# Performance work log

Measured on AMD Instinct MI355X. Metric: run time of the kernel, lower is better.

The kernel has to match this reference:

```python
import jax, jax.numpy as jnp
from jax import lax

D_MODEL = 1024
BATCH = 4
SEQ = 4096
DEPTH = 4

N_MEM = 256
MIX_HALF = D_MODEL // 2
A_HEADS = 4
A_HEAD_DIM = MIX_HALF // A_HEADS
DILATED_GROUPS = ((128, 1), (512, 4), (2048, 16))
PAD_MULTIPLE = 2048
RG_WIDTH = MIX_HALF
RG_BLOCKS = 4
RG_BLOCK_DIM = RG_WIDTH // RG_BLOCKS
RG_C = 8.0
CONV_WIDTH = 4
POOL_WINDOWS = (2, 4, 8, 16)
POOL_GROUP_DIM = D_MODEL // len(POOL_WINDOWS)
XA_HEADS = 4
XA_HEAD_DIM = D_MODEL // XA_HEADS
D_FF = 4 * D_MODEL
IN_COLS = 3 * MIX_HALF + 2 * RG_WIDTH
N_EVEN = (DEPTH + 1) // 2
N_ODD = DEPTH // 2
EPS = 1e-6


def rms_norm(x, g):
    xf = x.astype(jnp.float32)
    y = xf * lax.rsqrt(jnp.mean(xf * xf, axis=-1, keepdims=True) + EPS)
    return (y * g.astype(jnp.float32)).astype(x.dtype)


def dilated_window_attn(q, k, v, window, dilation):
    B, S, H, C = q.shape
    L = window // dilation
    nb = S // window

    def split(t):
        return t.reshape(B, nb, L, dilation, H, C)

    def with_prev(t):
        prev = jnp.pad(t, ((0, 0), (1, 0), (0, 0), (0, 0), (0, 0), (0, 0)))[:, :-1]
        return jnp.concatenate([prev, t], axis=2)

    qb = split(q)
    kc = with_prev(split(k))
    vc = with_prev(split(v))
    s = jnp.einsum('bnqrhc,bnkrhc->bnrhqk', qb, kc).astype(jnp.float32) * (C ** -0.5)
    qi = jnp.arange(L)[:, None]
    kj = jnp.arange(2 * L)[None, :]
    dist = qi + L - kj
    band = (dist >= 0) & (dist <= L)
    first = (jnp.arange(nb) == 0)[:, None, None]
    mask = band[None] & (jnp.logical_not(first) | (kj >= L)[None])
    s = jnp.where(mask[None, :, None, None], s, -jnp.inf)
    m = jnp.max(s, axis=-1, keepdims=True)
    p = jnp.exp(s - m)
    den = jnp.sum(p, axis=-1)
    o = jnp.einsum('bnrhqk,bnkrhc->bnqrhc', p, vc.astype(jnp.float32))
    den_t = den.transpose(0, 1, 4, 2, 3)
    o = o / den_t[..., None]
    lse = m[..., 0].transpose(0, 1, 4, 2, 3) + jnp.log(den_t)
    return o.reshape(B, S, H, C), lse.reshape(B, S, H)


def mixer_attn_rglru(h, w_in, q_g, k_g, conv_w, conv_b, ga_w, ga_b, gx_w, gx_b, lam, w_out):
    B, S, _ = h.shape
    proj = h @ w_in
    q, k, v, xr, gate = jnp.split(
        proj, [MIX_HALF, 2 * MIX_HALF, 3 * MIX_HALF, 3 * MIX_HALF + RG_WIDTH], axis=-1)

    q = rms_norm(q.reshape(B, S, A_HEADS, A_HEAD_DIM), q_g)
    k = rms_norm(k.reshape(B, S, A_HEADS, A_HEAD_DIM), k_g)
    v = v.reshape(B, S, A_HEADS, A_HEAD_DIM)
    Sp = -(-S // PAD_MULTIPLE) * PAD_MULTIPLE
    pad = ((0, 0), (0, Sp - S), (0, 0), (0, 0))
    qp, kp, vp = jnp.pad(q, pad), jnp.pad(k, pad), jnp.pad(v, pad)
    outs, lses = [], []
    for window, dilation in DILATED_GROUPS:
        o_g, lse_g = dilated_window_attn(qp, kp, vp, window, dilation)
        outs.append(o_g)
        lses.append(lse_g)
    wts = jax.nn.softmax(jnp.stack(lses), axis=0)
    o_a = jnp.sum(wts[..., None] * jnp.stack(outs), axis=0)[:, :S]
    o_a = o_a.reshape(B, S, MIX_HALF).astype(h.dtype)

    xpad = jnp.pad(xr, ((0, 0), (CONV_WIDTH - 1, 0), (0, 0)))
    xc = conv_b + sum(xpad[:, j:j + S] * conv_w[j] for j in range(CONV_WIDTH))
    xb = xc.reshape(B, S, RG_BLOCKS, RG_BLOCK_DIM)
    r = jax.nn.sigmoid(jnp.einsum('bsgc,gcd->bsgd', xb, ga_w).reshape(B, S, RG_WIDTH) + ga_b)
    i = jax.nn.sigmoid(jnp.einsum('bsgc,gcd->bsgd', xb, gx_w).reshape(B, S, RG_WIDTH) + gx_b)
    log_a = -RG_C * r.astype(jnp.float32) * jax.nn.softplus(-lam.astype(jnp.float32))
    a = jnp.exp(log_a)
    u = jnp.sqrt(-jnp.expm1(2.0 * log_a)) * (i * xc).astype(jnp.float32)

    def combine(e1, e2):
        a1, b1 = e1
        a2, b2 = e2
        return a1 * a2, a2 * b1 + b2

    _, hs = lax.associative_scan(combine, (a, u), axis=1)
    y_b = hs.astype(h.dtype) * jax.nn.gelu(gate)

    return jnp.concatenate([o_a, y_b], axis=-1) @ w_out


def pool_mixer(h, pool_w, scale):
    B, S, D = h.shape
    hf = h.astype(jnp.float32)
    cs = jnp.pad(jnp.cumsum(hf, axis=1), ((0, 0), (1, 0), (0, 0)))
    t = jnp.arange(S)
    diffs = []
    for g, w in enumerate(POOL_WINDOWS):
        sl = slice(g * POOL_GROUP_DIM, (g + 1) * POOL_GROUP_DIM)
        lo = jnp.maximum(t + 1 - w, 0)
        window_sum = cs[:, 1:, sl] - cs[:, lo, sl]
        count = jnp.minimum(t + 1, w).astype(jnp.float32)[None, :, None]
        diffs.append(window_sum / count - hf[..., sl])
    d = jnp.stack(diffs, axis=2)
    out = jnp.einsum('bsgc,gcd->bsgd', d, pool_w.astype(jnp.float32)).reshape(B, S, D)
    return (out * scale.astype(jnp.float32)).astype(h.dtype)


def memory_xattn(h, mem_n, w_q, w_kv, q_g, k_g, w_o):
    B, S, D = h.shape
    M = mem_n.shape[1]
    q = rms_norm((h @ w_q).reshape(B, S, XA_HEADS, XA_HEAD_DIM), q_g)
    k, v = jnp.split(mem_n @ w_kv, 2, axis=-1)
    k = rms_norm(k.reshape(B, M, XA_HEADS, XA_HEAD_DIM), k_g)
    v = v.reshape(B, M, XA_HEADS, XA_HEAD_DIM)
    s = jnp.einsum('bshc,bmhc->bhsm', q, k).astype(jnp.float32) * (XA_HEAD_DIM ** -0.5)
    p = jax.nn.softmax(s, axis=-1)
    o = jnp.einsum('bhsm,bmhc->bshc', p, v.astype(jnp.float32)).astype(h.dtype)
    return o.reshape(B, S, D) @ w_o


def sq_relu_mlp(h, w1, w2):
    return jnp.square(jax.nn.relu(h @ w1)) @ w2


def setup_inputs(seed: int = 0) -> dict:
    key = jax.random.key(seed)
    ks = jax.random.split(key, 26)
    f32 = jnp.float32

    def nrm(k, shape, fan_in):
        return jax.random.normal(k, shape, f32) * fan_in ** -0.5

    def gain(k, shape):
        return 1.0 + 0.02 * jax.random.normal(k, shape, f32)

    def bias(k, shape):
        return 0.02 * jax.random.normal(k, shape, f32)

    u = jax.random.uniform(ks[15], (N_EVEN, RG_WIDTH), f32, minval=0.9, maxval=0.999)
    s = u ** (1.0 / RG_C)
    lam = jnp.log(s) - jnp.log1p(-s)
    return {
        'x': jax.random.normal(ks[0], (BATCH, SEQ, D_MODEL), f32),
        'mem': jax.random.normal(ks[1], (BATCH, N_MEM, D_MODEL), f32),
        'mem_norm_g': gain(ks[2], (D_MODEL,)),
        'mix_norm_g': gain(ks[3], (DEPTH, D_MODEL)),
        'xattn_norm_g': gain(ks[4], (DEPTH, D_MODEL)),
        'mlp_norm_g': gain(ks[5], (DEPTH, D_MODEL)),
        'ev_w_in': nrm(ks[6], (N_EVEN, D_MODEL, IN_COLS), D_MODEL),
        'ev_q_norm_g': gain(ks[7], (N_EVEN, A_HEAD_DIM)),
        'ev_k_norm_g': gain(ks[8], (N_EVEN, A_HEAD_DIM)),
        'ev_conv_w': nrm(ks[9], (N_EVEN, CONV_WIDTH, RG_WIDTH), CONV_WIDTH),
        'ev_conv_b': bias(ks[10], (N_EVEN, RG_WIDTH)),
        'ev_gate_a_w': nrm(ks[11], (N_EVEN, RG_BLOCKS, RG_BLOCK_DIM, RG_BLOCK_DIM), RG_BLOCK_DIM),
        'ev_gate_a_b': bias(ks[12], (N_EVEN, RG_WIDTH)),
        'ev_gate_x_w': nrm(ks[13], (N_EVEN, RG_BLOCKS, RG_BLOCK_DIM, RG_BLOCK_DIM), RG_BLOCK_DIM),
        'ev_gate_x_b': bias(ks[14], (N_EVEN, RG_WIDTH)),
        'ev_lambda': lam,
        'ev_w_out': nrm(ks[16], (N_EVEN, 2 * MIX_HALF, D_MODEL), 2 * MIX_HALF),
        'od_pool_w': nrm(ks[17], (N_ODD, len(POOL_WINDOWS), POOL_GROUP_DIM, POOL_GROUP_DIM), POOL_GROUP_DIM),
        'od_scale': 0.5 + 0.05 * jax.random.normal(ks[18], (N_ODD, D_MODEL), f32),
        'xa_w_q': nrm(ks[19], (DEPTH, D_MODEL, D_MODEL), D_MODEL),
        'xa_w_kv': nrm(ks[20], (DEPTH, D_MODEL, 2 * D_MODEL), D_MODEL),
        'xa_q_norm_g': gain(ks[21], (DEPTH, XA_HEAD_DIM)),
        'xa_k_norm_g': gain(ks[22], (DEPTH, XA_HEAD_DIM)),
        'xa_w_o': nrm(ks[23], (DEPTH, D_MODEL, D_MODEL), D_MODEL),
        'mlp_w1': nrm(ks[24], (DEPTH, D_MODEL, D_FF), D_MODEL),
        'mlp_w2': nrm(ks[25], (DEPTH, D_FF, D_MODEL), D_FF),
    }


def reference(x, mem, mem_norm_g, mix_norm_g, xattn_norm_g, mlp_norm_g,
              ev_w_in, ev_q_norm_g, ev_k_norm_g, ev_conv_w, ev_conv_b,
              ev_gate_a_w, ev_gate_a_b, ev_gate_x_w, ev_gate_x_b, ev_lambda, ev_w_out,
              od_pool_w, od_scale,
              xa_w_q, xa_w_kv, xa_q_norm_g, xa_k_norm_g, xa_w_o,
              mlp_w1, mlp_w2):
    mem_n = rms_norm(mem, mem_norm_g)
    for l in range(DEPTH):
        h = rms_norm(x, mix_norm_g[l])
        if l % 2 == 0:
            e = l // 2
            x = x + mixer_attn_rglru(h, ev_w_in[e], ev_q_norm_g[e], ev_k_norm_g[e],
                                     ev_conv_w[e], ev_conv_b[e], ev_gate_a_w[e], ev_gate_a_b[e],
                                     ev_gate_x_w[e], ev_gate_x_b[e], ev_lambda[e], ev_w_out[e])
        else:
            o = l // 2
            x = x + pool_mixer(h, od_pool_w[o], od_scale[o])
        x = x + memory_xattn(rms_norm(x, xattn_norm_g[l]), mem_n, xa_w_q[l], xa_w_kv[l],
                             xa_q_norm_g[l], xa_k_norm_g[l], xa_w_o[l])
        x = x + sq_relu_mlp(rms_norm(x, mlp_norm_g[l]), mlp_w1[l], mlp_w2[l])
    return x
```

## Files before the change

### kernel.hip

```cpp
#include <hip/hip_runtime.h>
#include <cstdio>
#include <cstdint>

#ifndef MK_N_LAUNCHES
#define MK_N_LAUNCHES 1
#endif

namespace pg8 {
#define PG8_LAS __attribute__((address_space(3)))
typedef unsigned short bf16_t;
typedef short bf16x8 __attribute__((ext_vector_type(8)));
typedef float f32x4 __attribute__((ext_vector_type(4)));
typedef float f32x2 __attribute__((ext_vector_type(2)));
typedef unsigned u32x4 __attribute__((ext_vector_type(4)));
typedef unsigned u32x2 __attribute__((ext_vector_type(2)));
constexpr int BM = 256, BK = 64, HALF = 128, HTB = HALF * BK * 2, STAGE_BYTES = 8 * HTB, NXCD = 8, WGM = 8;

__host__ __device__ __forceinline__ int lds_byte(int r, int c) { const int st = (r >> 4) * 2 + (c >> 5), rr = r & 15, cc = c & 31, ob = rr * 64 + cc * 2; return st * 1024 + (ob ^ (((ob >> 9) & 1) << 5)); }
__host__ __device__ __forceinline__ void stage_rc(int b, int& R, int& C) { const int st = b / 1024, sb = b % 1024, swz = sb ^ (((sb >> 9) & 1) << 5); R = (st >> 1) * 16 + swz / 64; C = (st & 1) * 32 + (swz % 64) / 2; }
__host__ __device__ __forceinline__ int perm32(int rho) { const int n = rho >> 4, i = rho & 15; return 8 * (i >> 2) + 4 * n + (i & 3); }

struct Unit { int pm, pn; };
struct Gemm { const bf16_t* A; const bf16_t* Bt; int lda, ldb, K; int a_pm_mask, a_pn_cols; long b_pn_elems; int b_pm_shift; long b_batch_elems; };

struct StaticOrder {
    int nM, nN, nwg, G, c;
    __host__ __device__ void init(int nM_, int nN_, int G_, int c_) { nM = nM_; nN = nN_; nwg = nM * nN; G = G_; c = c_; }
    __host__ __device__ bool next(int i, Unit& u) const {
        const long L = (long)i * G + c; if (L >= nwg) return false;
        int wgid = (int)L; { const int q = nwg / NXCD, r = nwg % NXCD, xcd = wgid % NXCD, off = wgid / NXCD; wgid = (xcd < r ? xcd * (q + 1) : r * (q + 1) + (xcd - r) * q) + off; }
        const int nig = WGM * nN, gid = wgid / nig, fm = gid * WGM, gsz = (nM - fm) < WGM ? (nM - fm) : WGM;
        u.pm = fm + ((wgid % nig) % gsz); u.pn = (wgid % nig) / gsz; return true;
    }
};

__device__ __forceinline__ unsigned cvt_pk_bf16(float lo, float hi) { unsigned r; asm volatile("v_cvt_pk_bf16_f32 %0, %1, %2" : "=v"(r) : "v"(lo), "v"(hi)); return r; }

constexpr float EPS = 1e-6f;
template <int MODE> struct EpiBf16 {
    static constexpr bool PERM = true;
// ... 216 lines not shown
        unsigned* bar = b.bar;
        __builtin_amdgcn_s_waitcnt(0);
        unsigned nloc = b.st[0], nx = b.st[1];
        if (nloc == 0u) { xcd_barrier_complete(bar, b.x, nloc, nx); b.st[0] = nloc; b.st[1] = nx; }
        const unsigned old = xb_add(&bar[XB_XSUB(b.x)], 1u);
        const unsigned gen = old / nloc;
        if (old + 1u == (gen + 1u) * nloc) {
            __builtin_amdgcn_fence(__ATOMIC_RELEASE, "agent");
            asm volatile("s_waitcnt vmcnt(0)" ::: "memory");
            const unsigned og = xb_add(&bar[XB_TOP], 1u);
            const unsigned tg = og / nx;
            if (og + 1u == (tg + 1u) * nx) xb_add(&bar[XB_TOPGEN], 1u);
            else XB_SPIN(xb_ld(&bar[XB_TOPGEN]) == tg, bar);
            __builtin_amdgcn_fence(__ATOMIC_ACQUIRE, "agent");
            xb_add(&bar[XB_XGEN(b.x)], 1u);
            asm volatile("s_waitcnt vmcnt(0)" ::: "memory");
        } else {
            XB_SPIN(xb_ld(&bar[XB_XGEN(b.x)]) == gen, bar);
            __builtin_amdgcn_fence(__ATOMIC_ACQUIRE, "agent");
            asm volatile("s_waitcnt vmcnt(0)" ::: "memory");
        }
    }
    __syncthreads();
}

__device__ __forceinline__ float wave_sum(float v) {
#pragma unroll
    for (int o = 1; o < 64; o <<= 1) v += __shfl_xor(v, o);
    return v;
}

__device__ __forceinline__ void p0_transpose_item(const float* W, int K, int N, bf16* WT, const float* gain, LAS float* scr, int item, int lane) {
    const int nblk = N / 32, kb = item / nblk, nb = item % nblk, k0 = 64 * kb, n0 = 32 * nb;
#pragma unroll 8
    for (int i = 0; i < 32; ++i) { const int kk = 2 * i + (lane >> 5); float v = W[(size_t)(k0 + kk) * N + n0 + (lane & 31)]; if (gain) v *= gain[k0 + kk]; scr[kk * 33 + (lane & 31)] = v; }
    LDS_WAIT(); asm volatile("" ::: "memory");
    const int c = lane & 7;
#pragma unroll
    for (int j = 0; j < 4; ++j) { const int n = (lane >> 3) + 8 * j; const LAS float* s = scr + (8 * c) * 33 + n;
        v4u o; o.x = pk2(s[0 * 33], s[1 * 33]); o.y = pk2(s[2 * 33], s[3 * 33]); o.z = pk2(s[4 * 33], s[5 * 33]); o.w = pk2(s[6 * 33], s[7 * 33]);
        *(GAS v4u*)(WT + (size_t)(n0 + n) * K + k0 + 8 * c) = o; }
    LDS_WAIT(); asm volatile("" ::: "memory");
}

struct Ptrs {
    const float* in[26]; float* out; unsigned char* ws;
};

struct Args { Ptrs p; int ph_lo, ph_hi; };
__device__ __forceinline__ const float* ld_in(const Args& a, int i) { asm volatile("" : "+s"(i)); return a.p.in[i]; }
__device__ __forceinline__ float* ld_out(const Args& a) { int i = 0; asm volatile("" : "+s"(i)); return (&a.p.out)[i]; }
__device__ __forceinline__ unsigned char* ld_ws(const Args& a) { int i = 0; asm volatile("" : "+s"(i)); return (&a.p.ws)[i]; }
#define INP(i) ld_in(args, (i))
#define OUTP() ld_out(args)
__device__ __forceinline__ void p0_prologue(const Args& args, LAS unsigned char* lds, int gw, int NGW, int wave) {
    int tid_ = threadIdx.x; asm volatile("" : "+v"(tid_)); const int lane = tid_ & 63;
    LAS float* scr = (LAS float*)(lds + wave * 16384);
    unsigned char* ws = ld_ws(args);
    constexpr int I_WIN = 16 * 80, I_SQ = 16 * 32, I_G = 2 * 4, I_POOL = 4 * 8, I_KV = 16 * 64, I_W1 = 16 * 128, I_W2 = 64 * 32;
    constexpr int NITEMS = 2 * I_WIN + 2 * I_SQ + 16 * I_G + 8 * I_POOL + 4 * I_SQ + 4 * I_KV + 4 * I_SQ + 4 * I_W1 + 4 * I_W2;
    for (int it = gw; it < NITEMS; it += NGW) {
        int r = it;
        if (r < 4 * I_W1) { const int l = r / I_W1; p0_transpose_item(INP(24) + (size_t)l * D * FF, D, FF, (bf16*)(ws + WS_W1) + (size_t)l * FF * D, INP(5) + l * D, scr, r % I_W1, lane); continue; } r -= 4 * I_W1;
        if (r < 4 * I_W2) { const int l = r / I_W2; p0_transpose_item(INP(25) + (size_t)l * FF * D, FF, D, (bf16*)(ws + WS_W2) + (size_t)l * D * FF, nullptr, scr, r % I_W2, lane); continue; } r -= 4 * I_W2;
        if (r < 4 * I_KV) { const int l = r / I_KV; p0_transpose_item(INP(20) + (size_t)l * D * 2048, D, 2048, (bf16*)(ws + WS_WKV) + (size_t)l * 2048 * D, nullptr, scr, r % I_KV, lane); continue; } r -= 4 * I_KV;
        if (r < 2 * I_WIN) { const int e = r / I_WIN; p0_transpose_item(INP(6) + (size_t)e * D * INC, D, INC, (bf16*)(ws + WS_WIN) + (size_t)e * INC * D, INP(3) + (2 * e) * D, scr, r % I_WIN, lane); continue; } r -= 2 * I_WIN;
        if (r < 2 * I_SQ) { const int e = r / I_SQ; p0_transpose_item(INP(16) + (size_t)e * D * D, D, D, (bf16*)(ws + WS_WOUT) + (size_t)e * D * D, nullptr, scr, r % I_SQ, lane); continue; } r -= 2 * I_SQ;
// ... 101 lines not shown
    float dsum = 0.f; const bool first = (n == 0);
#pragma unroll
    for (int t = 0; t < 9; ++t)
#pragma unroll
        for (int e = 0; e < 4; ++e) { const int kk = 4 * G + e; bool ok = true;
            if (t == 0) ok = kk >= q; if (t == 8) ok = kk <= q; if (first && (w + t) < 8) ok = false;
            const float p = ok ? __builtin_amdgcn_exp2f(s[t][e]) : 0.f; s[t][e] = p; dsum += p; }
    dsum += __shfl_xor(dsum, 16); dsum += __shfl_xor(dsum, 32);
    f32x4 o[8];
#pragma unroll
    for (int nt = 0; nt < 8; ++nt) o[nt] = (f32x4){0.f, 0.f, 0.f, 0.f};
    const int q4 = q >> 2, pp = q & 3;
#pragma unroll
    for (int si = 0; si < 5; ++si) {
        v4u pw; pw.x = pk2(s[2 * si][0], s[2 * si][1]); pw.y = pk2(s[2 * si][2], s[2 * si][3]);
        if (si < 4) { pw.z = pk2(s[2 * si + 1][0], s[2 * si + 1][1]); pw.w = pk2(s[2 * si + 1][2], s[2 * si + 1][3]); } else { pw.z = 0u; pw.w = 0u; }
        const bf16x8 Pf = __builtin_bit_cast(bf16x8, pw);
        const int key0 = 16 * (w + 2 * si) + 4 * G + q4, key1 = (si < 4) ? key0 + 16 : key0;
        const int sw0 = (key0 & 7) << 1, sw1 = (key1 & 7) << 1;
#pragma unroll
        for (int nt = 0; nt < 8; ++nt) { const int chunk = 2 * nt + (pp >> 1);
            const s16x4 v0 = __builtin_bit_cast(s16x4, __builtin_amdgcn_ds_read_tr16_b64_v4i16((LAS s16x4*)(lds + 65536 + key0 * 256 + ((chunk ^ sw0) << 4) + (pp & 1) * 8)));
            const s16x4 v1 = __builtin_bit_cast(s16x4, __builtin_amdgcn_ds_read_tr16_b64_v4i16((LAS s16x4*)(lds + 65536 + key1 * 256 + ((chunk ^ sw1) << 4) + (pp & 1) * 8)));
            const bf16x8 Vf = (bf16x8){v0[0], v0[1], v0[2], v0[3], v1[0], v1[1], v1[2], v1[3]};
            o[nt] = __builtin_amdgcn_mfma_f32_16x16x32_bf16(Vf, Pf, o[nt], 0, 0, 0); }
    }
    bf16* np = num + ((size_t)g * T + qrow) * 512 + h * 128 + 4 * G;
#pragma unroll
    for (int nt = 0; nt < 8; ++nt) { v2u wv; wv.x = pk2(o[nt][0], o[nt][1]); wv.y = pk2(o[nt][2], o[nt][3]); *(GAS v2u*)(np + 16 * nt) = wv; }
    if (G == 0) den[((size_t)g * T + qrow) * 4 + h] = dsum;
    __syncthreads();
}

__device__ __forceinline__ float sigmoidf_(float x) { return 1.0f / (1.0f + __expf(-x)); }
__device__ __forceinline__ float gelu_tanh(float x) { const float u = 0.7978845608028654f * (x + 0.044715f * x * x * x); const float e = __expf(2.0f * u); return x * (1.0f - 1.0f / (e + 1.0f)); }
__device__ __forceinline__ void r1_unit(LAS unsigned char* lds, const bf16* proj, const float* cw, const float* cb, const bf16* GaT, const bf16* GxT, const float* ba, const float* bx, const float* lam,
                                        bf16* Y0, bf16* Y1, float* Aend, float* Hend, int uid, int tid) {
    asm volatile("" : "+v"(tid));
    const int g = uid & 3, chunk = (uid >> 2) & 31, b = uid >> 7, t0 = chunk * 128;
    const size_t rowb = (size_t)b * SEQ;
    LAS unsigned char* lxc = lds; LAS unsigned char* lgt = lds + 32768; LAS float* sumA = (LAS float*)(lds + 65536); LAS float* sumH = (LAS float*)(lds + 65536 + 4096);
    {
        const int c8 = tid & 15, ch0 = 128 * g + 8 * c8;
        float wj[4][8], bb[8];
#pragma unroll
        for (int jj = 0; jj < 4; ++jj) { const f32x4 a = *(const GAS f32x4*)(cw + jj * 512 + ch0), c = *(const GAS f32x4*)(cw + jj * 512 + ch0 + 4);
            wj[jj][0] = a[0]; wj[jj][1] = a[1]; wj[jj][2] = a[2]; wj[jj][3] = a[3]; wj[jj][4] = c[0]; wj[jj][5] = c[1]; wj[jj][6] = c[2]; wj[jj][7] = c[3]; }
        { const f32x4 a = *(const GAS f32x4*)(cb + ch0), c = *(const GAS f32x4*)(cb + ch0 + 4); bb[0] = a[0]; bb[1] = a[1]; bb[2] = a[2]; bb[3] = a[3]; bb[4] = c[0]; bb[5] = c[1]; bb[6] = c[2]; bb[7] = c[3]; }
#pragma unroll
        for (int i = 0; i < 4; ++i) { const int tt = (tid >> 4) + 32 * i, t = t0 + tt;
            float a[8];
#pragma unroll
            for (int e = 0; e < 8; ++e) a[e] = bb[e];
#pragma unroll
            for (int jj = 0; jj < 4; ++jj) { const int ts = t - 3 + jj;
                if (ts >= 0) { const v4u x = *(const GAS v4u*)(proj + (rowb + ts) * INC + 1536 + ch0);
                    a[0] += wj[jj][0] * bflo(x.x); a[1] += wj[jj][1] * bfhi(x.x); a[2] += wj[jj][2] * bflo(x.y); a[3] += wj[jj][3] * bfhi(x.y);
                    a[4] += wj[jj][4] * bflo(x.z); a[5] += wj[jj][5] * bfhi(x.z); a[6] += wj[jj][6] * bflo(x.w); a[7] += wj[jj][7] * bfhi(x.w); } }
            v4u o; o.x = pk2(a[0], a[1]); o.y = pk2(a[2], a[3]); o.z = pk2(a[4], a[5]); o.w = pk2(a[6], a[7]);
            *(LAS v4u*)(lxc + tt * 256 + ((c8 ^ (tt & 15)) << 4)) = o;
            *(LAS v4u*)(lgt + tt * 256 + ((c8 ^ (tt & 15)) << 4)) = *(const GAS v4u*)(proj + (rowb + t) * INC + 2048 + ch0); }
    }
    __syncthreads();
    const int w = tid >> 6, lane = tid & 63, q = lane & 15, G = lane >> 4;
    bf16x8 Xf[4];
#pragma unroll
    for (int ks = 0; ks < 4; ++ks) Xf[ks] = *(const LAS bf16x8*)(lxc + (16 * w + q) * 256 + (((4 * ks + G) ^ q) << 4));
    float Ac[8][4], Hc[8][4];
#pragma unroll
    for (int nt = 0; nt < 8; ++nt) {
        const int dd = 16 * nt + q, ch = 128 * g + dd;
        f32x4 aA = (f32x4){0.f, 0.f, 0.f, 0.f}, aX = (f32x4){0.f, 0.f, 0.f, 0.f};
#pragma unroll
        for (int ks = 0; ks < 4; ++ks) { const bf16x8 Wa = __builtin_bit_cast(bf16x8, *(const GAS v4u*)(GaT + dd * 128 + 32 * ks + 8 * G)), Wx = __builtin_bit_cast(bf16x8, *(const GAS v4u*)(GxT + dd * 128 + 32 * ks + 8 * G));
            aA = __builtin_amdgcn_mfma_f32_16x16x32_bf16(Xf[ks], Wa, aA, 0, 0, 0); aX = __builtin_amdgcn_mfma_f32_16x16x32_bf16(Xf[ks], Wx, aX, 0, 0, 0); }
        const float bav = ba[ch], bxv = bx[ch], lv = lam[ch]; const float sp8 = 8.0f * __logf(1.0f + __expf(-lv));
        float Arun = 1.f, Hrun = 0.f;
#pragma unroll
        for (int e = 0; e < 4; ++e) { const int tt = 16 * w + 4 * G + e;
            const float xcv = bf1(*(const LAS bf16*)(lxc + tt * 256 + (((dd >> 3) ^ (tt & 15)) << 4) + (dd & 7) * 2));
            const float rg = sigmoidf_(aA[e] + bav), ig = sigmoidf_(aX[e] + bxv), la = -sp8 * rg, a = __expf(la), u = sqrtf(-expm1f(2.0f * la)) * (ig * xcv);
            Hrun = a * Hrun + u; Arun = a * Arun; Ac[nt][e] = Arun; Hc[nt][e] = Hrun; }
        float Ai = Arun, Hi = Hrun;
        { const float Ap = __shfl_up(Ai, 16), Hp = __shfl_up(Hi, 16); if (G >= 1) { Hi = Ai * Hp + Hi; Ai = Ai * Ap; } }
        { const float Ap = __shfl_up(Ai, 32), Hp = __shfl_up(Hi, 32); if (G >= 2) { Hi = Ai * Hp + Hi; Ai = Ai * Ap; } }
        float Ae = __shfl_up(Ai, 16), He = __shfl_up(Hi, 16); if (G == 0) { Ae = 1.f; He = 0.f; }
#pragma unroll
        for (int e = 0; e < 4; ++e) { Hc[nt][e] = Hc[nt][e] + Ac[nt][e] * He; Ac[nt][e] = Ac[nt][e] * Ae; }
        if (G == 3) { sumA[w * 128 + dd] = Ai; sumH[w * 128 + dd] = Hi; }
    }
    __syncthreads();
#pragma unroll
    for (int nt = 0; nt < 8; ++nt) {
        const int dd = 16 * nt + q, ch = 128 * g + dd;
        float Ain = 1.f, Hin = 0.f;
        for (int w2 = 0; w2 < w; ++w2) { const float sa = sumA[w2 * 128 + dd], sh = sumH[w2 * 128 + dd]; Hin = sa * Hin + sh; Ain = sa * Ain; }
        if (w == 7 && G == 3) { const float sa = sumA[7 * 128 + dd], sh = sumH[7 * 128 + dd]; Aend[(size_t)(b * 32 + chunk) * 512 + ch] = sa * Ain; Hend[(size_t)(b * 32 + chunk) * 512 + ch] = sa * Hin + sh; }
#pragma unroll
        for (int e = 0; e < 4; ++e) { const int tt = 16 * w + 4 * G + e;
            const float gt = bf1(*(const LAS bf16*)(lgt + tt * 256 + (((dd >> 3) ^ (tt & 15)) << 4) + (dd & 7) * 2)); const float gg = gelu_tanh(gt);
            const float Pv = Ac[nt][e] * Ain, hl = Hc[nt][e] + Ac[nt][e] * Hin;
            const size_t off = (rowb + t0 + tt) * 512 + ch; Y0[off] = f2bf(hl * gg); Y1[off] = f2bf(Pv * gg); }
    }
    __syncthreads();
}

__device__ __forceinline__ void post_unit(LAS unsigned char* lds, const bf16* num, const float* den, const bf16* Y0, const bf16* Y1, const float* Aend, const float* Hend, bf16* aout, int uid, int tid) {
    asm volatile("" : "+v"(tid));
    const int row0 = uid * 64, b = row0 >> 12, chunk = (row0 & 4095) >> 7;
    LAS float* hin = (LAS float*)lds;
    { float H = 0.f; const float* ae = Aend + (size_t)(b * 32) * 512 + tid; const float* he = Hend + (size_t)(b * 32) * 512 + tid;
      for (int s = 0; s < chunk; ++s) H = ae[(size_t)s * 512] * H + he[(size_t)s * 512];
      hin[tid] = H; }
    __syncthreads();
    const int c8 = tid & 63, rsub = tid >> 6;
    float hv[8];
#pragma unroll
    for (int e = 0; e < 8; ++e) hv[e] = hin[8 * c8 + e];
#pragma unroll
    for (int i = 0; i < 8; ++i) { const size_t row = row0 + rsub + 8 * i;
        {
            const v4u a = *(const GAS v4u*)(Y0 + row * 512 + 8 * c8), p = *(const GAS v4u*)(Y1 + row * 512 + 8 * c8); v4u o;
            o.x = pk2(bflo(a.x) + bflo(p.x) * hv[0], bfhi(a.x) + bfhi(p.x) * hv[1]); o.y = pk2(bflo(a.y) + bflo(p.y) * hv[2], bfhi(a.y) + bfhi(p.y) * hv[3]);
            o.z = pk2(bflo(a.z) + bflo(p.z) * hv[4], bfhi(a.z) + bfhi(p.z) * hv[5]); o.w = pk2(bflo(a.w) + bflo(p.w) * hv[6], bfhi(a.w) + bfhi(p.w) * hv[7]);
            *(GAS v4u*)(aout + row * 1024 + 512 + 8 * c8) = o; }
        {
            const int h = c8 >> 4;
            const float dn = den[((size_t)0 * T + row) * 4 + h] + den[((size_t)1 * T + row) * 4 + h] + den[((size_t)2 * T + row) * 4 + h]; const float inv = 1.0f / dn;
            const v4u a = *(const GAS v4u*)(num + ((size_t)0 * T + row) * 512 + 8 * c8), bq = *(const GAS v4u*)(num + ((size_t)1 * T + row) * 512 + 8 * c8), c = *(const GAS v4u*)(num + ((size_t)2 * T + row) * 512 + 8 * c8); v4u o;
            o.x = pk2((bflo(a.x) + bflo(bq.x) + bflo(c.x)) * inv, (bfhi(a.x) + bfhi(bq.x) + bfhi(c.x)) * inv); o.y = pk2((bflo(a.y) + bflo(bq.y) + bflo(c.y)) * inv, (bfhi(a.y) + bfhi(bq.y) + bfhi(c.y)) * inv);
            o.z = pk2((bflo(a.z) + bflo(bq.z) + bflo(c.z)) * inv, (bfhi(a.z) + bfhi(bq.z) + bfhi(c.z)) * inv); o.w = pk2((bflo(a.w) + bflo(bq.w) + bflo(c.w)) * inv, (bfhi(a.w) + bfhi(bq.w) + bfhi(c.w)) * inv);
            *(GAS v4u*)(aout + row * 1024 + 8 * c8) = o; }
    }
    __syncthreads();
}
// ... 18 lines not shown
        sum += hcur;
        const int cnt = (t + 1 < wlen) ? t + 1 : wlen; const float inv = 1.0f / (float)cnt;
        const f32x4 dv = sum * inv - hcur;
        v2u o; o.x = pk2(dv[0], dv[1]); o.y = pk2(dv[2], dv[3]); *(GAS v2u*)(dd + row * 1024 + c) = o;
        const int told = t - wlen + 1;
        if (told >= 0) sum -= *(const GAS f32x4*)(x + (row - wlen + 1) * 1024 + c) * rs[15 + 32 * half + k - wlen + 1]; }
    __syncthreads();
}

#ifndef MK_TEST
constexpr int N_PHASES = 41;
__global__ void __launch_bounds__(NWAVES * 64, 2) mk_fwd(Args args) {
    extern __shared__ __attribute__((aligned(16))) unsigned char lds_raw[];
    LAS unsigned char* lds = (LAS unsigned char*)lds_raw;
    volatile LAS unsigned* MISC = (volatile LAS unsigned*)(lds + MISC_OFF);
#define ws ld_ws(args)
    const int tid = threadIdx.x, wave = __builtin_amdgcn_readfirstlane(tid >> 6);
    const int G = gridDim.x, bid = blockIdx.x;
    const int vcu = (G % 8 == 0) ? (bid % 8) * (G / 8) + bid / 8 : bid;
    const int gw = vcu * NWAVES + wave, NGW = G * NWAVES;
    for (int u = tid; u < (LDS_BYTES - LDSCTL_OFF) / 4; u += NWAVES * 64) ((LAS unsigned*)(lds + LDSCTL_OFF))[u] = 0u;
    __syncthreads();
    unsigned* ctl = (unsigned*)(ws + WS_CTL);
    XcdBarrier bar; bar.bar = ctl + 1024; bar.x = 0; bar.st = nullptr;
    if (MK_N_LAUNCHES == 1) bar = xcd_barrier_post(ctl + 1024, MISC + 8);
#if MK_N_LAUNCHES != 1
    const int lo = args.ph_lo, hi = args.ph_hi;
#endif
#if MK_N_LAUNCHES == 1
#define IN(k) true
#else
#define IN(k) (lo <= (k) && (k) < hi)
#endif
#define SEAM(k) do { if (MK_N_LAUNCHES == 1 && (k) + 1 < N_PHASES) xcd_barrier(bar); } while (0)

#define SS ((float*)(ws + WS_SS))
#define QSS ((float*)(ws + WS_QSS))
#define LSUM ((float*)(ws + WS_LSUM))
#define DEN ((float*)(ws + WS_DEN))
#define AEND ((float*)(ws + WS_AEND))
#define HEND ((float*)(ws + WS_HEND))
#define XB ((bf16*)(ws + WS_XB))
#define PROJ ((bf16*)(ws + WS_PROJ))
#define NUM ((bf16*)(ws + WS_NUM))
#define AOUT ((bf16*)(ws + WS_AOUT))
#define QB ((bf16*)(ws + WS_Q))
#define PB ((bf16*)(ws + WS_P))
#define OB ((bf16*)(ws + WS_O))
#define HID ((bf16*)(ws + WS_HID))
#define Y0 ((bf16*)(ws + WS_Y0))
#define Y1 ((bf16*)(ws + WS_Y1))
#define KVRAW ((bf16*)((unsigned char*)OUTP() + DO_KVRAW))
#define MEMN ((bf16*)((unsigned char*)OUTP() + DO_MEMN))
#ifndef NO_PRO
    if (IN(0)) { p0_prologue(args, lds, gw, NGW, wave); SEAM(0); }
#endif

    for (int l = 0; l < 4; ++l) {
        const int pb = 1 + 10 * l;
        const float* xin = (l == 0) ? INP(0) : OUTP();
        if ((l & 1) == 0) {
            const int e = l >> 1;
            if (IN(pb + 0)) {
                { pg8::Gemm g{XB, (const bf16*)(ws + WS_WIN) + (size_t)e * INC * D, D, D, D, ~0, 0, (long)256 * D, 30, 0};
                  pg8::StaticOrder S; S.init(T / 256, INC / 256, G, bid);
                  pg8::EpiBf16<1> E{PROJ, INC, SS, nullptr};
                  pg8::gemm_phase(lds, g, S, E); }
                if (l == 0) { pg8::Gemm g{MEMN, (const bf16*)(ws + WS_WKV), D, D, D, 3, 0, (long)256 * D, 2, (long)2048 * D};
                  pg8::StaticOrder S; S.init(16, 8, G - 128, bid >= 128 ? bid - 128 : (1 << 20));
                  pg8::EpiBf16<0> E{KVRAW, 2048, nullptr, nullptr};
                  pg8::gemm_phase(lds, g, S, E); }
                SEAM(pb + 0); }
            if (IN(pb + 1)) {
#ifndef NO_KVF
                if (l == 0) kv_finalize(args, gw, NGW);
#endif
                for (int u = bid; u < 2048; u += G) {
#ifndef NO_ATTN
                    if (u < 1536) attn_unit(lds, PROJ, INP(7) + e * 128, INP(8) + e * 128, NUM, DEN, u, tid);
#endif
#ifndef NO_R1
                    if (u >= 1536) r1_unit(lds, PROJ, INP(9) + e * 2048, INP(10) + e * 512, (const bf16*)(ws + WS_GT) + (size_t)((e * 2 + 0) * 4 + ((u - 1536) & 3)) * 16384, (const bf16*)(ws + WS_GT) + (size_t)((e * 2 + 1) * 4 + ((u - 1536) & 3)) * 16384,
                                 INP(12) + e * 512, INP(14) + e * 512, INP(15) + e * 512, Y0, Y1, AEND, HEND, u - 1536, tid);
#endif
                }
                SEAM(pb + 1); }
            if (IN(pb + 2)) {
#ifndef NO_POST
                for (int u = bid; u < 256; u += G) post_unit(lds, NUM, DEN, Y0, Y1, AEND, HEND, AOUT, u, tid);
#endif
                SEAM(pb + 2); }
            if (IN(pb + 3)) {
                pg8::Gemm g{AOUT, (const bf16*)(ws + WS_WOUT) + (size_t)e * D * D, D, D, D, ~0, 0, (long)256 * D, 30, 0};
                pg8::StaticOrder S; S.init(T / 256, 4, G, bid);
                pg8::EpiRes E{xin, OUTP(), XB, SS, nullptr};
                pg8::gemm_phase(lds, g, S, E);
                SEAM(pb + 3); }
        } else {
            const int o = l >> 1;
            if (IN(pb + 0)) {
#ifndef NO_POOL
                for (int u = bid; u < 256; u += G) poolprep_unit(lds, OUTP(), SS, AOUT, u, tid);
#endif
                SEAM(pb + 0); }
            if (IN(pb + 1)) {
                pg8::Gemm g{AOUT, (const bf16*)(ws + WS_POOLT) + (size_t)o * 4 * 65536, D, 256, 256, ~0, 256, (long)65536, 30, 0};
                pg8::StaticOrder S; S.init(T / 256, 4, G, bid);
                pg8::EpiRes E{OUTP(), OUTP(), XB, SS, INP(18) + o * D};
                pg8::gemm_phase(lds, g, S, E);
                SEAM(pb + 3); }
        }
        if (IN(pb + 4)) {
            pg8::Gemm g{XB, (const bf16*)(ws + WS_WQ) + (size_t)l * D * D, D, D, D, ~0, 0, (long)256 * D, 30, 0};
            pg8::StaticOrder S; S.init(T / 256, 4, G, bid);
            pg8::EpiBf16<3> E{QB, D, SS, QSS};
            pg8::gemm_phase(lds, g, S, E);
            SEAM(pb + 4); }
        if (IN(pb + 5)) {
            pg8::Gemm g{QB, (const bf16*)(ws + WS_KN) + (size_t)l * 16 * 65536, D, 256, 256, ~0, 256, (long)65536, 4, (long)4 * 65536};
            pg8::StaticOrder S; S.init(T / 256, 4, G, bid);
            pg8::EpiBf16<4> E{PB, D, QSS, LSUM};
            pg8::gemm_phase(lds, g, S, E);
            SEAM(pb + 5); }
        if (IN(pb + 6)) {
            pg8::Gemm g{PB, (const bf16*)(ws + WS_VT) + (size_t)l * 16 * 65536, D, 256, 256, ~0, 256, (long)65536, 4, (long)4 * 65536};
            pg8::StaticOrder S; S.init(T / 256, 4, G, bid);
            pg8::EpiBf16<5> E{OB, D, LSUM, nullptr};
            pg8::gemm_phase(lds, g, S, E);
            SEAM(pb + 6); }
        if (IN(pb + 7)) {
            pg8::Gemm g{OB, (const bf16*)(ws + WS_WO) + (size_t)l * D * D, D, D, D, ~0, 0, (long)256 * D, 30, 0};
            pg8::StaticOrder S; S.init(T / 256, 4, G, bid);
            pg8::EpiRes E{OUTP(), OUTP(), XB, SS, nullptr};
            pg8::gemm_phase(lds, g, S, E);
            SEAM(pb + 7); }
        if (IN(pb + 8)) {
            pg8::Gemm g{XB, (const bf16*)(ws + WS_W1) + (size_t)l * FF * D, D, D, D, ~0, 0, (long)256 * D, 30, 0};
            pg8::StaticOrder S; S.init(T / 256, FF / 256, G, bid);
            pg8::EpiBf16<2> E{HID, FF, SS, nullptr};
            pg8::gemm_phase(lds, g, S, E);
            SEAM(pb + 8); }
        if (IN(pb + 9)) {
            pg8::Gemm g{HID, (const bf16*)(ws + WS_W2) + (size_t)l * D * FF, FF, FF, FF, ~0, 0, (long)256 * FF, 30, 0};
            pg8::StaticOrder S; S.init(T / 256, 4, G, bid);
            pg8::EpiRes E{OUTP(), OUTP(), XB, SS, nullptr};
            pg8::gemm_phase(lds, g, S, E);
            SEAM(pb + 9); }
    }
#undef IN
#undef SEAM
#undef ws
}

extern "C" void kernel_launch(void* const* d_in, const int* in_sizes, int n_in, void* d_out, int out_size, void* d_ws, size_t ws_size, hipStream_t stream) {
    static int grid = 0;
    if (grid == 0) {
        if (n_in != 26 || in_sizes[0] != T * D || out_size != T * D || ws_size < WS_END) { fprintf(stderr, "kernel_launch: unexpected shapes: n_in %d in0 %d out %d ws %zu (need %zu); nothing launched\n", n_in, n_in > 0 ? in_sizes[0] : -1, out_size, ws_size, (size_t)WS_END); grid = -1; return; }
        int dev = 0, cus = 0, per_cu = 0;
        if (hipGetDevice(&dev) != hipSuccess || hipDeviceGetAttribute(&cus, hipDeviceAttributeMultiprocessorCount, dev) != hipSuccess) { grid = -1; return; }
        if (hipFuncSetAttribute((const void*)mk_fwd, hipFuncAttributeMaxDynamicSharedMemorySize, LDS_BYTES) != hipSuccess) { fprintf(stderr, "kernel_launch: hipFuncSetAttribute failed\n"); grid = -1; return; }
        if (hipOccupancyMaxActiveBlocksPerMultiprocessor(&per_cu, (const void*)mk_fwd, NWAVES * 64, LDS_BYTES) != hipSuccess || per_cu < 1) fprintf(stderr, "kernel_launch: occupancy query reports %d\n", per_cu);
        (void)hipGetLastError();
        grid = cus;
        if (grid != 256) fprintf(stderr, "kernel_launch: %d CUs (built for 256)\n", grid);
    }
    if (grid < 0) return;
    (void)hipMemsetAsync((char*)d_ws + WS_CTL, 0, CTL_ZERO_BYTES, stream);
    Args a{};
    for (int i = 0; i < 26; ++i) a.p.in[i] = (const float*)d_in[i];
    a.p.out = (float*)d_out; a.p.ws = (unsigned char*)d_ws;
    if (MK_N_LAUNCHES == 1) { a.ph_lo = 0; a.ph_hi = N_PHASES; hipLaunchKernelGGL(mk_fwd, dim3(grid), dim3(NWAVES * 64), LDS_BYTES, stream, a); }
    else {
        for (int k = 0; k < N_PHASES; ++k) {
            const int l = (k - 1) / 10, s = (k - 1) % 10;
            if (k > 0 && (l & 1) == 1 && (s == 2 || s == 3)) continue;
            a.ph_lo = k; a.ph_hi = k + 1; hipLaunchKernelGGL(mk_fwd, dim3(grid), dim3(NWAVES * 64), LDS_BYTES, stream, a);
        }
    }
}
// ... 2 lines not shown
```

Before: 2.782 ms.

## Restructure RG-LRU scan per-wave over channels and add phase-repeat timing knobs

The r1_unit recurrence is reorganised so that each wave owns 16 channels and walks all 128 timesteps in 16-row tiles, carrying the running state in registers. This replaces the old per-wave time-slice layout, which needed a cross-wave LDS prefix combine. Gate weights are hoisted into registers, sigmoid, exp and rcp switch to hardware intrinsics, expm1 becomes a polynomial, and outputs are staged in LDS for coalesced vector stores. The diff also adds REP_* macros that repeat each phase for profiling (all default to 1), plus a full unroll in the transpose. The longer serial time loop per wave may reduce latency hiding, and the polynomial expm1 changes numerics for large arguments.

Measured after the change: 2.766 ms. About the same (-0.6%).

```diff
diff --git a/kernel.hip b/kernel.hip
--- a/kernel.hip
+++ b/kernel.hip
@@ -6,6 +6,59 @@
 #define MK_N_LAUNCHES 1
 #endif
 
+#ifndef REP_P0
+#define REP_P0 1
+#endif
+#ifndef REP_A1
+#define REP_A1 1
+#endif
+#ifndef REP_A2
+#define REP_A2 1
+#endif
+#ifndef REP_A3
+#define REP_A3 1
+#endif
+#ifndef REP_A4
+#define REP_A4 1
+#endif
+#ifndef REP_B1
+#define REP_B1 1
+#endif
+#ifndef REP_B2
+#define REP_B2 1
+#endif
+#ifndef REP_X1
+#define REP_X1 1
+#endif
+#ifndef REP_X2
+#define REP_X2 1
+#endif
+#ifndef REP_X3
+#define REP_X3 1
+#endif
+#ifndef REP_X4
+#define REP_X4 1
+#endif
+#ifndef REP_M1
+#define REP_M1 1
+#endif
+#ifndef REP_M2
+#define REP_M2 1
+#endif
+#ifndef REP_BAR
+#define REP_BAR 1
+#endif
+#ifndef REP_ATTN
+#define REP_ATTN 1
+#endif
+#ifndef REP_R1
+#define REP_R1 1
+#endif
+#ifndef REP_KVF
+#define REP_KVF 1
+#endif
+#define REPEAT(n) for (int rep_ = 0; rep_ < (n); ++rep_)
+#define REP_SEAM(n) do { if (rep_ + 1 < (n)) xcd_barrier(bar); } while (0)
 namespace pg8 {
 #define PG8_LAS __attribute__((address_space(3)))
 typedef unsigned short bf16_t;
@@ -288,7 +341,7 @@
 
 __device__ __forceinline__ void p0_transpose_item(const float* W, int K, int N, bf16* WT, const float* gain, LAS float* scr, int item, int lane) {
     const int nblk = N / 32, kb = item / nblk, nb = item % nblk, k0 = 64 * kb, n0 = 32 * nb;
-#pragma unroll 8
+#pragma unroll
     for (int i = 0; i < 32; ++i) { const int kk = 2 * i + (lane >> 5); float v = W[(size_t)(k0 + kk) * N + n0 + (lane & 31)]; if (gain) v *= gain[k0 + kk]; scr[kk * 33 + (lane & 31)] = v; }
     LDS_WAIT(); asm volatile("" ::: "memory");
     const int c = lane & 7;
@@ -456,14 +509,15 @@
     __syncthreads();
 }
 
-__device__ __forceinline__ float sigmoidf_(float x) { return 1.0f / (1.0f + __expf(-x)); }
-__device__ __forceinline__ float gelu_tanh(float x) { const float u = 0.7978845608028654f * (x + 0.044715f * x * x * x); const float e = __expf(2.0f * u); return x * (1.0f - 1.0f / (e + 1.0f)); }
+__device__ __forceinline__ float rcp_(float x) { return __builtin_amdgcn_rcpf(x); }
+__device__ __forceinline__ float sigmoid_fast(float x) { return rcp_(1.0f + __builtin_amdgcn_exp2f(-LOG2E * x)); }
+__device__ __forceinline__ float gelu_tanh(float x) { const float u = 0.7978845608028654f * (x + 0.044715f * x * x * x); const float e = __builtin_amdgcn_exp2f((2.0f * LOG2E) * u); return x * (1.0f - rcp_(e + 1.0f)); }
 __device__ __forceinline__ void r1_unit(LAS unsigned char* lds, const bf16* proj, const float* cw, const float* cb, const bf16* GaT, const bf16* GxT, const float* ba, const float* bx, const float* lam,
                                         bf16* Y0, bf16* Y1, float* Aend, float* Hend, int uid, int tid) {
     asm volatile("" : "+v"(tid));
     const int g = uid & 3, chunk = (uid >> 2) & 31, b = uid >> 7, t0 = chunk * 128;
     const size_t rowb = (size_t)b * SEQ;
-    LAS unsigned char* lxc = lds; LAS unsigned char* lgt = lds + 32768; LAS float* sumA = (LAS float*)(lds + 65536); LAS float* sumH = (LAS float*)(lds + 65536 + 4096);
+    LAS unsigned char* lxc = lds; LAS unsigned char* lgt = lds + 32768; LAS unsigned char* ly0 = lds + 65536; LAS unsigned char* ly1 = lds + 98304;
     {
         const int c8 = tid & 15, ch0 = 128 * g + 8 * c8;
         float wj[4][8], bb[8];
@@ -485,46 +539,50 @@
             *(LAS v4u*)(lxc + tt * 256 + ((c8 ^ (tt & 15)) << 4)) = o;
             *(LAS v4u*)(lgt + tt * 256 + ((c8 ^ (tt & 15)) << 4)) = *(const GAS v4u*)(proj + (rowb + t) * INC + 2048 + ch0); }
     }
-    __syncthreads();
     const int w = tid >> 6, lane = tid & 63, q = lane & 15, G = lane >> 4;
-    bf16x8 Xf[4];
-#pragma unroll
-    for (int ks = 0; ks < 4; ++ks) Xf[ks] = *(const LAS bf16x8*)(lxc + (16 * w + q) * 256 + (((4 * ks + G) ^ q) << 4));
-    float Ac[8][4], Hc[8][4];
-#pragma unroll
-    for (int nt = 0; nt < 8; ++nt) {
-        const int dd = 16 * nt + q, ch = 128 * g + dd;
+    const int dd = 16 * w + q, ch = 128 * g + dd;
+    bf16x8 Wa[4], Wx[4];
+#pragma unroll
+    for (int ks = 0; ks < 4; ++ks) { Wa[ks] = __builtin_bit_cast(bf16x8, *(const GAS v4u*)(GaT + dd * 128 + 32 * ks + 8 * G)); Wx[ks] = __builtin_bit_cast(bf16x8, *(const GAS v4u*)(GxT + dd * 128 + 32 * ks + 8 * G)); }
+    const float bav = ba[ch], bxv = bx[ch], lv = lam[ch]; const float sp8 = 8.0f * __logf(1.0f + __expf(-lv));
+    __syncthreads();
+    float Arun = 1.f, Hrun = 0.f;
+    const int xoff = ((dd >> 3) << 4), xlo = (dd & 7) * 2;
+#pragma unroll 2
+    for (int tt8 = 0; tt8 < 8; ++tt8) {
         f32x4 aA = (f32x4){0.f, 0.f, 0.f, 0.f}, aX = (f32x4){0.f, 0.f, 0.f, 0.f};
 #pragma unroll
-        for (int ks = 0; ks < 4; ++ks) { const bf16x8 Wa = __builtin_bit_cast(bf16x8, *(const GAS v4u*)(GaT + dd * 128 + 32 * ks + 8 * G)), Wx = __builtin_bit_cast(bf16x8, *(const GAS v4u*)(GxT + dd * 128 + 32 * ks + 8 * G));
-            aA = __builtin_amdgcn_mfma_f32_16x16x32_bf16(Xf[ks], Wa, aA, 0, 0, 0); aX = __builtin_amdgcn_mfma_f32_16x16x32_bf16(Xf[ks], Wx, aX, 0, 0, 0); }
-        const float bav = ba[ch], bxv = bx[ch], lv = lam[ch]; const float sp8 = 8.0f * __logf(1.0f + __expf(-lv));
-        float Arun = 1.f, Hrun = 0.f;
-#pragma unroll
-        for (int e = 0; e < 4; ++e) { const int tt = 16 * w + 4 * G + e;
-            const float xcv = bf1(*(const LAS bf16*)(lxc + tt * 256 + (((dd >> 3) ^ (tt & 15)) << 4) + (dd & 7) * 2));
-            const float rg = sigmoidf_(aA[e] + bav), ig = sigmoidf_(aX[e] + bxv), la = -sp8 * rg, a = __expf(la), u = sqrtf(-expm1f(2.0f * la)) * (ig * xcv);
-            Hrun = a * Hrun + u; Arun = a * Arun; Ac[nt][e] = Arun; Hc[nt][e] = Hrun; }
-        float Ai = Arun, Hi = Hrun;
+        for (int ks = 0; ks < 4; ++ks) { const bf16x8 Xf = *(const LAS bf16x8*)(lxc + (16 * tt8 + q) * 256 + (((4 * ks + G) ^ q) << 4));
+            aA = __builtin_amdgcn_mfma_f32_16x16x32_bf16(Xf, Wa[ks], aA, 0, 0, 0); aX = __builtin_amdgcn_mfma_f32_16x16x32_bf16(Xf, Wx[ks], aX, 0, 0, 0); }
+        float Ac[4], Hc[4]; float Ar = 1.f, Hr = 0.f;
+#pragma unroll
+        for (int e = 0; e < 4; ++e) { const int tt = 16 * tt8 + 4 * G + e;
+            const float xcv = bf1(*(const LAS bf16*)(lxc + tt * 256 + (xoff ^ ((tt & 15) << 4)) + xlo));
+            const float rg = sigmoid_fast(aA[e] + bav), ig = sigmoid_fast(aX[e] + bxv), la = -sp8 * rg, a = __builtin_amdgcn_exp2f(LOG2E * la);
+            const float y = 2.0f * la; float pl = 1.0f / 120.0f; pl = pl * y + (1.0f / 24.0f); pl = pl * y + (1.0f / 6.0f); pl = pl * y + 0.5f; pl = pl * y + 1.0f;
+            const float u = __builtin_amdgcn_sqrtf(-y * pl) * (ig * xcv);
+            Hr = a * Hr + u; Ar = a * Ar; Ac[e] = Ar; Hc[e] = Hr; }
+        float Ai = Ar, Hi = Hr;
         { const float Ap = __shfl_up(Ai, 16), Hp = __shfl_up(Hi, 16); if (G >= 1) { Hi = Ai * Hp + Hi; Ai = Ai * Ap; } }
         { const float Ap = __shfl_up(Ai, 32), Hp = __shfl_up(Hi, 32); if (G >= 2) { Hi = Ai * Hp + Hi; Ai = Ai * Ap; } }
         float Ae = __shfl_up(Ai, 16), He = __shfl_up(Hi, 16); if (G == 0) { Ae = 1.f; He = 0.f; }
-#pragma unroll
-        for (int e = 0; e < 4; ++e) { Hc[nt][e] = Hc[nt][e] + Ac[nt][e] * He; Ac[nt][e] = Ac[nt][e] * Ae; }
-        if (G == 3) { sumA[w * 128 + dd] = Ai; sumH[w * 128 + dd] = Hi; }
-    }
-    __syncthreads();
-#pragma unroll
-    for (int nt = 0; nt < 8; ++nt) {
-        const int dd = 16 * nt + q, ch = 128 * g + dd;
-        float Ain = 1.f, Hin = 0.f;
-        for (int w2 = 0; w2 < w; ++w2) { const float sa = sumA[w2 * 128 + dd], sh = sumH[w2 * 128 + dd]; Hin = sa * Hin + sh; Ain = sa * Ain; }
-        if (w == 7 && G == 3) { const float sa = sumA[7 * 128 + dd], sh = sumH[7 * 128 + dd]; Aend[(size_t)(b * 32 + chunk) * 512 + ch] = sa * Ain; Hend[(size_t)(b * 32 + chunk) * 512 + ch] = sa * Hin + sh; }
-#pragma unroll
-        for (int e = 0; e < 4; ++e) { const int tt = 16 * w + 4 * G + e;
-            const float gt = bf1(*(const LAS bf16*)(lgt + tt * 256 + (((dd >> 3) ^ (tt & 15)) << 4) + (dd & 7) * 2)); const float gg = gelu_tanh(gt);
-            const float Pv = Ac[nt][e] * Ain, hl = Hc[nt][e] + Ac[nt][e] * Hin;
-            const size_t off = (rowb + t0 + tt) * 512 + ch; Y0[off] = f2bf(hl * gg); Y1[off] = f2bf(Pv * gg); }
+        const float At = __shfl(Ai, 48 + q), Ht = __shfl(Hi, 48 + q);
+        const float Ap0 = Ae * Arun, Hp0 = Ae * Hrun + He;
+#pragma unroll
+        for (int e = 0; e < 4; ++e) { const int tt = 16 * tt8 + 4 * G + e;
+            const float Pv = Ac[e] * Ap0, hl = Hc[e] + Ac[e] * Hp0;
+            const int so = tt * 256 + (xoff ^ ((tt & 15) << 4)) + xlo;
+            const float gg = gelu_tanh(bf1(*(const LAS bf16*)(lgt + so)));
+            *(LAS bf16*)(ly0 + so) = f2bf(hl * gg); *(LAS bf16*)(ly1 + so) = f2bf(Pv * gg); }
+        Hrun = At * Hrun + Ht; Arun = At * Arun;
+    }
+    if (G == 0) { Aend[(size_t)(b * 32 + chunk) * 512 + ch] = Arun; Hend[(size_t)(b * 32 + chunk) * 512 + ch] = Hrun; }
+    __syncthreads();
+    {
+        const int c8 = tid & 15;
+#pragma unroll
+        for (int i = 0; i < 4; ++i) { const int tt = (tid >> 4) + 32 * i; const int so = tt * 256 + ((c8 ^ (tt & 15)) << 4); const size_t off = (rowb + t0 + tt) * 512 + 128 * g + 8 * c8;
+            *(GAS v4u*)(Y0 + off) = *(const LAS v4u*)(ly0 + so); *(GAS v4u*)(Y1 + off) = *(const LAS v4u*)(ly1 + so); }
     }
     __syncthreads();
 }
@@ -609,7 +667,8 @@
 #else
 #define IN(k) (lo <= (k) && (k) < hi)
 #endif
-#define SEAM(k) do { if (MK_N_LAUNCHES == 1 && (k) + 1 < N_PHASES) xcd_barrier(bar); } while (0)
+#define SEAM(k) do { if (MK_N_LAUNCHES == 1 && (k) + 1 < N_PHASES) { for (int b_ = 0; b_ < REP_BAR; ++b_) xcd_barrier(bar); } } while (0)
+#define ZEROS ((const float*)(ws + WS_CTL + 32768))
 
 #define SS ((float*)(ws + WS_SS))
 #define QSS ((float*)(ws + WS_QSS))
@@ -630,7 +689,7 @@
 #define KVRAW ((bf16*)((unsigned char*)OUTP() + DO_KVRAW))
 #define MEMN ((bf16*)((unsigned char*)OUTP() + DO_MEMN))
 #ifndef NO_PRO
-    if (IN(0)) { p0_prologue(args, lds, gw, NGW, wave); SEAM(0); }
+    if (IN(0)) { REPEAT(REP_P0) { p0_prologue(args, lds, gw, NGW, wave); REP_SEAM(REP_P0); } SEAM(0); }
 #endif
 
     for (int l = 0; l < 4; ++l) {
@@ -638,7 +697,7 @@
         const float* xin = (l == 0) ? INP(0) : OUTP();
         if ((l & 1) == 0) {
             const int e = l >> 1;
-            if (IN(pb + 0)) {
+            if (IN(pb + 0)) { REPEAT(REP_A1) {
                 { pg8::Gemm g{XB, (const bf16*)(ws + WS_WIN) + (size_t)e * INC * D, D, D, D, ~0, 0, (long)256 * D, 30, 0};
                   pg8::StaticOrder S; S.init(T / 256, INC / 256, G, bid);
                   pg8::EpiBf16<1> E{PROJ, INC, SS, nullptr};
@@ -647,81 +706,93 @@
                   pg8::StaticOrder S; S.init(16, 8, G - 128, bid >= 128 ? bid - 128 : (1 << 20));
                   pg8::EpiBf16<0> E{KVRAW, 2048, nullptr, nullptr};
                   pg8::gemm_phase(lds, g, S, E); }
+                REP_SEAM(REP_A1); }
                 SEAM(pb + 0); }
-            if (IN(pb + 1)) {
+            if (IN(pb + 1)) { REPEAT(REP_A2) {
 #ifndef NO_KVF
-                if (l == 0) kv_finalize(args, gw, NGW);
+                if (l == 0) for (int r2_ = 0; r2_ < REP_KVF; ++r2_) kv_finalize(args, gw, NGW);
 #endif
                 for (int u = bid; u < 2048; u += G) {
 #ifndef NO_ATTN
-                    if (u < 1536) attn_unit(lds, PROJ, INP(7) + e * 128, INP(8) + e * 128, NUM, DEN, u, tid);
+                    if (u < 1536) for (int r2_ = 0; r2_ < REP_ATTN; ++r2_) attn_unit(lds, PROJ, INP(7) + e * 128, INP(8) + e * 128, NUM, DEN, u, tid);
 #endif
 #ifndef NO_R1
-                    if (u >= 1536) r1_unit(lds, PROJ, INP(9) + e * 2048, INP(10) + e * 512, (const bf16*)(ws + WS_GT) + (size_t)((e * 2 + 0) * 4 + ((u - 1536) & 3)) * 16384, (const bf16*)(ws + WS_GT) + (size_t)((e * 2 + 1) * 4 + ((u - 1536) & 3)) * 16384,
+                    if (u >= 1536) for (int r2_ = 0; r2_ < REP_R1; ++r2_) r1_unit(lds, PROJ, INP(9) + e * 2048, INP(10) + e * 512, (const bf16*)(ws + WS_GT) + (size_t)((e * 2 + 0) * 4 + ((u - 1536) & 3)) * 16384, (const bf16*)(ws + WS_GT) + (size_t)((e * 2 + 1) * 4 + ((u - 1536) & 3)) * 16384,
                                  INP(12) + e * 512, INP(14) + e * 512, INP(15) + e * 512, Y0, Y1, AEND, HEND, u - 1536, tid);
 #endif
                 }
+                REP_SEAM(REP_A2); }
                 SEAM(pb + 1); }
-            if (IN(pb + 2)) {
+            if (IN(pb + 2)) { REPEAT(REP_A3) {
 #ifndef NO_POST
                 for (int u = bid; u < 256; u += G) post_unit(lds, NUM, DEN, Y0, Y1, AEND, HEND, AOUT, u, tid);
 #endif
+                REP_SEAM(REP_A3); }
                 SEAM(pb + 2); }
-            if (IN(pb + 3)) {
+            if (IN(pb + 3)) { REPEAT(REP_A4) {
                 pg8::Gemm g{AOUT, (const bf16*)(ws + WS_WOUT) + (size_t)e * D * D, D, D, D, ~0, 0, (long)256 * D, 30, 0};
                 pg8::StaticOrder S; S.init(T / 256, 4, G, bid);
-                pg8::EpiRes E{xin, OUTP(), XB, SS, nullptr};
+                pg8::EpiRes E{rep_ ? OUTP() : xin, OUTP(), XB, SS, rep_ ? ZEROS : nullptr};
                 pg8::gemm_phase(lds, g, S, E);
+                REP_SEAM(REP_A4); }
                 SEAM(pb + 3); }
         } else {
             const int o = l >> 1;
-            if (IN(pb + 0)) {
+            if (IN(pb + 0)) { REPEAT(REP_B1) {
 #ifndef NO_POOL
                 for (int u = bid; u < 256; u += G) poolprep_unit(lds, OUTP(), SS, AOUT, u, tid);
 #endif
+                REP_SEAM(REP_B1); }
                 SEAM(pb + 0); }
-            if (IN(pb + 1)) {
+            if (IN(pb + 1)) { REPEAT(REP_B2) {
                 pg8::Gemm g{AOUT, (const bf16*)(ws + WS_POOLT) + (size_t)o * 4 * 65536, D, 256, 256, ~0, 256, (long)65536, 30, 0};
                 pg8::StaticOrder S; S.init(T / 256, 4, G, bid);
-                pg8::EpiRes E{OUTP(), OUTP(), XB, SS, INP(18) + o * D};
+                pg8::EpiRes E{OUTP(), OUTP(), XB, SS, rep_ ? ZEROS : INP(18) + o * D};
                 pg8::gemm_phase(lds, g, S, E);
+                REP_SEAM(REP_B2); }
                 SEAM(pb + 3); }
         }
-        if (IN(pb + 4)) {
+        if (IN(pb + 4)) { REPEAT(REP_X1) {
             pg8::Gemm g{XB, (const bf16*)(ws + WS_WQ) + (size_t)l * D * D, D, D, D, ~0, 0, (long)256 * D, 30, 0};
             pg8::StaticOrder S; S.init(T / 256, 4, G, bid);
             pg8::EpiBf16<3> E{QB, D, SS, QSS};
             pg8::gemm_phase(lds, g, S, E);
+            REP_SEAM(REP_X1); }
             SEAM(pb + 4); }
-        if (IN(pb + 5)) {
+        if (IN(pb + 5)) { REPEAT(REP_X2) {
             pg8::Gemm g{QB, (const bf16*)(ws + WS_KN) + (size_t)l * 16 * 65536, D, 256, 256, ~0, 256, (long)65536, 4, (long)4 * 65536};
             pg8::StaticOrder S; S.init(T / 256, 4, G, bid);
             pg8::EpiBf16<4> E{PB, D, QSS, LSUM};
             pg8::gemm_phase(lds, g, S, E);
+            REP_SEAM(REP_X2); }
             SEAM(pb + 5); }
-        if (IN(pb + 6)) {
+        if (IN(pb + 6)) { REPEAT(REP_X3) {
             pg8::Gemm g{PB, (const bf16*)(ws + WS_VT) + (size_t)l * 16 * 65536, D, 256, 256, ~0, 256, (long)65536, 4, (long)4 * 65536};
             pg8::StaticOrder S; S.init(T / 256, 4, G, bid);
             pg8::EpiBf16<5> E{OB, D, LSUM, nullptr};
             pg8::gemm_phase(lds, g, S, E);
+            REP_SEAM(REP_X3); }
             SEAM(pb + 6); }
-        if (IN(pb + 7)) {
+        if (IN(pb + 7)) { REPEAT(REP_X4) {
             pg8::Gemm g{OB, (const bf16*)(ws + WS_WO) + (size_t)l * D * D, D, D, D, ~0, 0, (long)256 * D, 30, 0};
             pg8::StaticOrder S; S.init(T / 256, 4, G, bid);
-            pg8::EpiRes E{OUTP(), OUTP(), XB, SS, nullptr};
+            pg8::EpiRes E{OUTP(), OUTP(), XB, SS, rep_ ? ZEROS : nullptr};
             pg8::gemm_phase(lds, g, S, E);
+            REP_SEAM(REP_X4); }
             SEAM(pb + 7); }
-        if (IN(pb + 8)) {
+        if (IN(pb + 8)) { REPEAT(REP_M1) {
             pg8::Gemm g{XB, (const bf16*)(ws + WS_W1) + (size_t)l * FF * D, D, D, D, ~0, 0, (long)256 * D, 30, 0};
             pg8::StaticOrder S; S.init(T / 256, FF / 256, G, bid);
             pg8::EpiBf16<2> E{HID, FF, SS, nullptr};
             pg8::gemm_phase(lds, g, S, E);
+            REP_SEAM(REP_M1); }
             SEAM(pb + 8); }
-        if (IN(pb + 9)) {
+        if (IN(pb + 9)) { REPEAT(REP_M2) {
             pg8::Gemm g{HID, (const bf16*)(ws + WS_W2) + (size_t)l * D * FF, FF, FF, FF, ~0, 0, (long)256 * FF, 30, 0};
             pg8::StaticOrder S; S.init(T / 256, 4, G, bid);
-            pg8::EpiRes E{OUTP(), OUTP(), XB, SS, nullptr};
+            pg8::EpiRes E{OUTP(), OUTP(), XB, SS, rep_ ? ZEROS : nullptr};
             pg8::gemm_phase(lds, g, S, E);
+            REP_SEAM(REP_M2); }
             SEAM(pb + 9); }
     }
 #undef IN
```
